# Performance work log

Hardware: AMD Instinct MI355X
Metric: run time of the kernel (lower is better)

The kernel has to match this reference:

```python
"""Hybrid decoder layer with parallel head groups (Hymba-style integration).

One pre-RMSNorm, one combined input projection whose output columns are partitioned
between two token mixers that read the same normalised input:
  A: causal sliding-window grouped-query attention (window 128) with learned per-head
     attention sinks (gpt-oss style), banded 128-query blocks.
  B: causal dilated sliding-window attention (LongNet mixture of dilations): every B head
     evaluates the (window, dilation) patterns (128,1), (512,4), (2048,16). Keys at
     distances 0, d, 2d, ..., window are gathered by stride (sequence regrouped into
     stride-d subsequences) and the three pattern outputs are combined with weights
     proportional to their softmax denominators.
Both mixers use QK-norm and partial rotary (first quarter of head dims, theta 5e5).
Head-group outputs are concatenated and mapped by one output projection, followed by a
pre-RMSNorm squared-ReLU MLP.

Inputs:  x (BATCH, SEQ, D_MODEL) float32, positions (BATCH, SEQ) int32, per-layer
         parameters stacked on a leading DEPTH axis.
Output:  (BATCH, SEQ, D_MODEL).
"""
import jax, jax.numpy as jnp
from jax import lax

D_MODEL = 1024
BATCH = 32
SEQ = 2048
DEPTH = 1

HEAD_DIM = 64
N_HEADS_A = 8
N_KV_HEADS_A = 2
GROUP_A = N_HEADS_A // N_KV_HEADS_A
N_HEADS_B = 8
WINDOW_A = 128
DILATED_PATTERNS = ((128, 1), (512, 4), (2048, 16))
ROPE_THETA = 500000.0
ROPE_DIM = HEAD_DIM // 4
D_FF = 4 * D_MODEL
BLOCK = 128
EPS = 1e-6

WIDTH_QA = N_HEADS_A * HEAD_DIM
WIDTH_KA = N_KV_HEADS_A * HEAD_DIM
WIDTH_B = N_HEADS_B * HEAD_DIM
MIX_WIDTH = WIDTH_QA + WIDTH_B
PROJ_WIDTH = WIDTH_QA + 2 * WIDTH_KA + 3 * WIDTH_B
SPLITS = (WIDTH_QA,
          WIDTH_QA + WIDTH_KA,
          WIDTH_QA + 2 * WIDTH_KA,
          WIDTH_QA + 2 * WIDTH_KA + WIDTH_B,
          WIDTH_QA + 2 * WIDTH_KA + 2 * WIDTH_B)


def rms_norm(t, gain):
    t32 = t.astype(jnp.float32)
    y = t32 * lax.rsqrt(jnp.mean(t32 * t32, axis=-1, keepdims=True) + EPS)
    return (y * gain.astype(jnp.float32)).astype(t.dtype)


def rope_tables(positions):
    inv_freq = ROPE_THETA ** (-(jnp.arange(0, ROPE_DIM, 2, dtype=jnp.float32) / ROPE_DIM))
    ang = positions.astype(jnp.float32)[..., None] * inv_freq
    return jnp.cos(ang)[:, :, None, :], jnp.sin(ang)[:, :, None, :]


def apply_partial_rope(t, cos, sin):
    rot = t[..., :ROPE_DIM].astype(jnp.float32)
    x1, x2 = rot[..., :ROPE_DIM // 2], rot[..., ROPE_DIM // 2:]
    r = jnp.concatenate([x1 * cos - x2 * sin, x2 * cos + x1 * sin], axis=-1)
    return jnp.concatenate([r.astype(t.dtype), t[..., ROPE_DIM:]], axis=-1)


def banded_attention(q, k, v, max_dist, sinks=None):
    """Causal banded attention: query t sees keys s with 0 <= t - s <= max_dist (<= BLOCK).
    q (N, L, Hkv, G, D); k, v (N, L, Hkv, D); sinks (Hkv, G) or None.
    Returns out (N, L, Hkv, G, D) and log-sum-exp of scores (N, L, Hkv, G) (sink excluded)."""
    n, L, hkv, g, dh = q.shape
    nb = -(-L // BLOCK)
    pad = nb * BLOCK - L
    q = jnp.pad(q, ((0, 0), (0, pad), (0, 0), (0, 0), (0, 0)))
    kv_pad = ((0, 0), (BLOCK, pad), (0, 0), (0, 0))
    kb = jnp.pad(k, kv_pad).reshape(n, nb + 1, BLOCK, hkv, dh)
    vb = jnp.pad(v, kv_pad).reshape(n, nb + 1, BLOCK, hkv, dh)
    kw = jnp.concatenate([kb[:, :-1], kb[:, 1:]], axis=2)
    vw = jnp.concatenate([vb[:, :-1], vb[:, 1:]], axis=2)
    qb = q.reshape(n, nb, BLOCK, hkv, g, dh)
    s = jnp.einsum('nbqhgd,nbkhd->nbhgqk', qb, kw,
                   preferred_element_type=jnp.float32) * (dh ** -0.5)
    qi = jnp.arange(BLOCK)[:, None]
    kj = jnp.arange(2 * BLOCK)[None, :]
    dist = BLOCK + qi - kj
    band = (dist >= 0) & (dist <= max_dist)
    blk = jnp.arange(nb)[:, None, None]
    mask = band[None] & ((blk > 0) | (kj[None] >= BLOCK))
    s = jnp.where(mask[:, None, None], s, -jnp.inf)
    m = jnp.max(s, axis=-1)
    if sinks is not None:
        sink = sinks.astype(jnp.float32)[:, :, None]
        m = jnp.maximum(m, sink)
    p = jnp.exp(s - m[..., None])
    den = jnp.sum(p, axis=-1)
    lse = m + jnp.log(den)
    if sinks is not None:
        den = den + jnp.exp(sink - m)
    p = p / den[..., None]
    o = jnp.einsum('nbhgqk,nbkhd->nbqhgd', p.astype(v.dtype), vw)
    o = o.reshape(n, nb * BLOCK, hkv, g, dh)[:, :L]
    lse = jnp.transpose(lse, (0, 1, 4, 2, 3)).reshape(n, nb * BLOCK, hkv, g)[:, :L]
    return o, lse


def dilated_attention(q, k, v):
    """Causal LongNet-style mixture of dilated sliding windows. q, k, v (B, S, H, D)."""
    b, s, h, dh = q.shape
    outs, lses = [], []
    for window, dil in DILATED_PATTERNS:
        sub = s // dil
        def to_sub(t):
            return t.reshape(b, sub, dil, h, dh).transpose(0, 2, 1, 3, 4).reshape(b * dil, sub, h, dh)
        o, lse = banded_attention(to_sub(q)[:, :, :, None], to_sub(k), to_sub(v), window // dil)
        outs.append(o[:, :, :, 0].reshape(b, dil, sub, h, dh).transpose(0, 2, 1, 3, 4).reshape(b, s, h, dh))
        lses.append(lse[..., 0].reshape(b, dil, sub, h).transpose(0, 2, 1, 3).reshape(b, s, h))
    wts = jax.nn.softmax(jnp.stack(lses, axis=0), axis=0)
    out = sum(wts[i][..., None] * outs[i].astype(jnp.float32) for i in range(len(outs)))
    return out.astype(q.dtype)


def setup_inputs(seed: int = 0) -> dict:
    key = jax.random.key(seed)
    ks = jax.random.split(key, 14)
    f32 = jnp.float32
    x = jax.random.normal(ks[0], (BATCH, SEQ, D_MODEL), f32)
    offsets = jax.random.randint(ks[1], (BATCH, 1), 0, 4096, dtype=jnp.int32)
    positions = offsets + jnp.arange(SEQ, dtype=jnp.int32)[None, :]
    gain = lambda k, n: 1.0 + 0.1 * jax.random.normal(k, (DEPTH, n), f32)
    return {
        "x": x,
        "positions": positions,
        "attn_norm_gain": gain(ks[2], D_MODEL),
        "w_in": jax.random.normal(ks[3], (DEPTH, D_MODEL, PROJ_WIDTH), f32) * D_MODEL ** -0.5,
        "q_norm_a": gain(ks[4], HEAD_DIM),
        "k_norm_a": gain(ks[5], HEAD_DIM),
        "sinks_a": 0.5 * jax.random.normal(ks[6], (DEPTH, N_HEADS_A), f32),
        "q_norm_b": gain(ks[7], HEAD_DIM),
        "k_norm_b": gain(ks[8], HEAD_DIM),
        "w_out": jax.random.normal(ks[9], (DEPTH, MIX_WIDTH, D_MODEL), f32) * MIX_WIDTH ** -0.5,
        "mlp_norm_gain": gain(ks[10], D_MODEL),
        "w_up": jax.random.normal(ks[11], (DEPTH, D_MODEL, D_FF), f32) * D_MODEL ** -0.5,
        "w_down": jax.random.normal(ks[12], (DEPTH, D_FF, D_MODEL), f32) * D_FF ** -0.5,
    }


def reference(x, positions, attn_norm_gain, w_in, q_norm_a, k_norm_a, sinks_a,
              q_norm_b, k_norm_b, w_out, mlp_norm_gain, w_up, w_down):
    b, s, _ = x.shape
    cos, sin = rope_tables(positions)
    h = x
    for layer in range(DEPTH):
        hn = rms_norm(h, attn_norm_gain[layer])
        proj = hn @ w_in[layer]
        qa, ka, va, qb, kb, vb = jnp.split(proj, SPLITS, axis=-1)
        qa = qa.reshape(b, s, N_HEADS_A, HEAD_DIM)
        ka = ka.reshape(b, s, N_KV_HEADS_A, HEAD_DIM)
        va = va.reshape(b, s, N_KV_HEADS_A, HEAD_DIM)
        qb = qb.reshape(b, s, N_HEADS_B, HEAD_DIM)
        kb = kb.reshape(b, s, N_HEADS_B, HEAD_DIM)
        vb = vb.reshape(b, s, N_HEADS_B, HEAD_DIM)
        qa = apply_partial_rope(rms_norm(qa, q_norm_a[layer]), cos, sin)
        ka = apply_partial_rope(rms_norm(ka, k_norm_a[layer]), cos, sin)
        qb = apply_partial_rope(rms_norm(qb, q_norm_b[layer]), cos, sin)
        kb = apply_partial_rope(rms_norm(kb, k_norm_b[layer]), cos, sin)
        oa, _ = banded_attention(qa.reshape(b, s, N_KV_HEADS_A, GROUP_A, HEAD_DIM), ka, va,
                                 WINDOW_A - 1, sinks_a[layer].reshape(N_KV_HEADS_A, GROUP_A))
        ob = dilated_attention(qb, kb, vb)
        mix = jnp.concatenate([oa.reshape(b, s, WIDTH_QA), ob.reshape(b, s, WIDTH_B)], axis=-1)
        h = h + mix @ w_out[layer]
        hn = rms_norm(h, mlp_norm_gain[layer])
        h = h + jnp.square(jax.nn.relu(hn @ w_up[layer])) @ w_down[layer]
    return h
```

## Files before the change

### kernel.hip

```cpp
#include <hip/hip_runtime.h>
#include <cstdio>
#include <cstdint>

#ifndef MK_N_LAUNCHES
#define MK_N_LAUNCHES 1
#endif
#ifndef REPEAT_MASK
#define REPEAT_MASK 0
#endif
#ifndef PROBE_MODE
#define PROBE_MODE 0
#endif
#define REP(k) for (int rep_ = 0; rep_ < 1 + ((REPEAT_MASK >> (k)) & 1); ++rep_)

namespace pg8 {
#define PG8_LAS __attribute__((address_space(3)))
typedef unsigned short bf16_t;
typedef short bf16x8 __attribute__((ext_vector_type(8)));
typedef float f32x4 __attribute__((ext_vector_type(4)));
typedef unsigned u32x4 __attribute__((ext_vector_type(4)));
constexpr int BM = 256, BK = 64, HALF = 128, HTB = HALF * BK * 2  , STAGE_BYTES = 8 * HTB, NXCD = 8, WGM = 8;

__host__ __device__ __forceinline__ int lds_byte(int r, int c) { const int st = (r >> 4) * 2 + (c >> 5), rr = r & 15, cc = c & 31, ob = rr * 64 + cc * 2; return st * 1024 + (ob ^ (((ob >> 9) & 1) << 5)); }
__host__ __device__ __forceinline__ void stage_rc(int b, int& R, int& C) { const int st = b / 1024, sb = b % 1024, swz = sb ^ (((sb >> 9) & 1) << 5); R = (st >> 1) * 16 + swz / 64; C = (st & 1) * 32 + (swz % 64) / 2; }
__host__ __device__ __forceinline__ int perm32(int rho) { const int n = rho >> 4, i = rho & 15; return 8 * (i >> 2) + 4 * n + (i & 3); }

struct Unit { int pm, pn; };
struct Gemm { const bf16_t* A; const bf16_t* Bt; int M, N, K; };

struct StaticOrder {
    int nM, nN, nwg, G, c;
    __host__ __device__ void init(int M, int N, int G_, int c_) { nM = M / BM; nN = N / BM; nwg = nM * nN; G = G_; c = c_; }
    __host__ __device__ bool next(int i, Unit& u) const {
        const long L = (long)i * G + c; if (L >= nwg) return false;
        int wgid = (int)L; { const int q = nwg / NXCD, r = nwg % NXCD, xcd = wgid % NXCD, off = wgid / NXCD; wgid = (xcd < r ? xcd * (q + 1) : r * (q + 1) + (xcd - r) * q) + off; }
        const int nig = WGM * nN, gid = wgid / nig, fm = gid * WGM, gsz = (nM - fm) < WGM ? (nM - fm) : WGM;
        u.pm = fm + ((wgid % nig) % gsz); u.pn = (wgid % nig) / gsz; return true;
    }
};

__device__ __forceinline__ unsigned cvt_pk_bf16(float lo, float hi) { unsigned r; asm volatile("v_cvt_pk_bf16_f32 %0, %1, %2" : "=v"(r) : "v"(lo), "v"(hi)); return r; }

constexpr float QK_EPS = 1e-6f;
constexpr float C2 = 0.125f * 1.4426950408889634f;

struct EpiQKV {
    bf16_t* O; int ldc; const float* gqa; const float* gka; const float* gqb; const float* gkb; const float* rope;
    __device__ __forceinline__ void operator()(const f32x4 (&acc)[2][2][4][2], const Unit& u, int wr, int wc, int fr, int fq) const {
        const int pn = u.pn; int mode = 0; const float* g = gqa;
        if (pn < 2) { mode = 1; g = gqa; } else if (pn == 2) { if (wc < 2) { mode = 2; g = gka; } } else if (pn < 5) { mode = 1; g = gqb; } else if (pn < 7) { mode = 2; g = gkb; }
        const int row0 = u.pm * BM + wr * 64 + fr, col0 = pn * BM + wc * 64 + 8 * fq;
        if (mode == 0) {
#pragma unroll
            for (int ai = 0; ai < 2; ++ai)
#pragma unroll
                for (int m = 0; m < 4; ++m) { bf16_t* rowp = O + (size_t)(row0 + ai * HALF + m * 16) * ldc + col0;
#pragma unroll
                    for (int bj = 0; bj < 2; ++bj) { const f32x4 v0 = acc[ai][bj][m][0], v1 = acc[ai][bj][m][1]; u32x4 w;
                        w.x = cvt_pk_bf16(v0[0], v0[1]); w.y = cvt_pk_bf16(v0[2], v0[3]); w.z = cvt_pk_bf16(v1[0], v1[1]); w.w = cvt_pk_bf16(v1[2], v1[3]);
                        *(u32x4*)(rowp + bj * 32) = w; } }
            return;
        }
        f32x4 gv[2][2];
#pragma unroll
        for (int bj = 0; bj < 2; ++bj)
#pragma unroll
            for (int n = 0; n < 2; ++n) gv[bj][n] = *(const f32x4*)(g + 32 * bj + 8 * fq + 4 * n);
        const float sc = (mode == 1) ? C2 : 1.0f;
        const float sgn = (fq == 0) ? -1.0f : 1.0f;
#pragma unroll
        for (int ai = 0; ai < 2; ++ai)
#pragma unroll
            for (int m = 0; m < 4; ++m) {
                const int row = row0 + ai * HALF + m * 16;
                float ss = 0.f;
#pragma unroll
                for (int bj = 0; bj < 2; ++bj)
#pragma unroll
                    for (int n = 0; n < 2; ++n) { const f32x4 x = acc[ai][bj][m][n]; ss += (x[0] * x[0] + x[1] * x[1]) + (x[2] * x[2] + x[3] * x[3]); }
                ss += __shfl_xor(ss, 16); ss += __shfl_xor(ss, 32);
                const float rs = __builtin_amdgcn_rsqf(ss * (1.0f / 64.0f) + QK_EPS);
                f32x4 y[2][2];
#pragma unroll
                for (int bj = 0; bj < 2; ++bj)
#pragma unroll
                    for (int n = 0; n < 2; ++n) y[bj][n] = acc[ai][bj][m][n] * rs * gv[bj][n];
                const f32x4 c0 = *(const f32x4*)(rope + (size_t)row * 16), c1 = *(const f32x4*)(rope + (size_t)row * 16 + 4);
                const f32x4 s0 = *(const f32x4*)(rope + (size_t)row * 16 + 8), s1 = *(const f32x4*)(rope + (size_t)row * 16 + 12);
                f32x4 p0, p1;
#pragma unroll
                for (int e = 0; e < 4; ++e) { p0[e] = __shfl_xor(y[0][0][e], 16); p1[e] = __shfl_xor(y[0][1][e], 16); }
                if (fq < 2) { y[0][0] = y[0][0] * c0 + p0 * s0 * sgn; y[0][1] = y[0][1] * c1 + p1 * s1 * sgn; }
                bf16_t* rowp = O + (size_t)row * ldc + col0;
#pragma unroll
                for (int bj = 0; bj < 2; ++bj) { const f32x4 v0 = y[bj][0] * sc, v1 = y[bj][1] * sc; u32x4 w;
                    w.x = cvt_pk_bf16(v0[0], v0[1]); w.y = cvt_pk_bf16(v0[2], v0[3]); w.z = cvt_pk_bf16(v1[0], v1[1]); w.w = cvt_pk_bf16(v1[2], v1[3]);
                    *(u32x4*)(rowp + bj * 32) = w; }
            }
    }
};

struct EpiOut {
    const float* x; float* h; bf16_t* hb; float* ssp; int ldc;
    __device__ __forceinline__ void operator()(const f32x4 (&acc)[2][2][4][2], const Unit& u, int wr, int wc, int fr, int fq) const {
        const int row0 = u.pm * BM + wr * 64 + fr, col0 = u.pn * BM + wc * 64 + 8 * fq;
#pragma unroll
        for (int ai = 0; ai < 2; ++ai)
#pragma unroll
            for (int m = 0; m < 4; ++m) {
                const int row = row0 + ai * HALF + m * 16; const size_t off = (size_t)row * ldc + col0; float ss = 0.f;
#pragma unroll
                for (int bj = 0; bj < 2; ++bj) {
                    const f32x4 x0 = *(const f32x4*)(x + off + bj * 32), x1 = *(const f32x4*)(x + off + bj * 32 + 4);
                    const f32x4 v0 = acc[ai][bj][m][0] + x0, v1 = acc[ai][bj][m][1] + x1;
                    *(f32x4*)(h + off + bj * 32) = v0; *(f32x4*)(h + off + bj * 32 + 4) = v1;
                    u32x4 w; w.x = cvt_pk_bf16(v0[0], v0[1]); w.y = cvt_pk_bf16(v0[2], v0[3]); w.z = cvt_pk_bf16(v1[0], v1[1]); w.w = cvt_pk_bf16(v1[2], v1[3]);
                    *(u32x4*)(hb + off + bj * 32) = w;
                    ss += (v0[0] * v0[0] + v0[1] * v0[1]) + (v0[2] * v0[2] + v0[3] * v0[3]) + (v1[0] * v1[0] + v1[1] * v1[1]) + (v1[2] * v1[2] + v1[3] * v1[3]);
                }
                ss += __shfl_xor(ss, 16); ss += __shfl_xor(ss, 32);
                if (fq == 0) ssp[(size_t)row * 16 + u.pn * 4 + wc] = ss;
            }
    }
};

struct EpiUp {
    const float* ssp; bf16_t* hid; int ldc; float inv_n, eps;
    __device__ __forceinline__ void operator()(const f32x4 (&acc)[2][2][4][2], const Unit& u, int wr, int wc, int fr, int fq) const {
        const int row0 = u.pm * BM + wr * 64 + fr, col0 = u.pn * BM + wc * 64 + 8 * fq;
#pragma unroll
        for (int ai = 0; ai < 2; ++ai)
#pragma unroll
            for (int m = 0; m < 4; ++m) {
                const int row = row0 + ai * HALF + m * 16;
                const f32x4 a = *(const f32x4*)(ssp + (size_t)row * 16), b = *(const f32x4*)(ssp + (size_t)row * 16 + 4), c = *(const f32x4*)(ssp + (size_t)row * 16 + 8), d = *(const f32x4*)(ssp + (size_t)row * 16 + 12);
                const f32x4 t = (a + b) + (c + d); const float ss = (t[0] + t[1]) + (t[2] + t[3]);
                const float rs = __builtin_amdgcn_rsqf(ss * inv_n + eps);
                bf16_t* rowp = hid + (size_t)row * ldc + col0;
#pragma unroll
                for (int bj = 0; bj < 2; ++bj) { f32x4 v0 = acc[ai][bj][m][0] * rs, v1 = acc[ai][bj][m][1] * rs;
#pragma unroll
                    for (int e = 0; e < 4; ++e) { const float r0 = __builtin_fmaxf(v0[e], 0.f), r1 = __builtin_fmaxf(v1[e], 0.f); v0[e] = r0 * r0; v1[e] = r1 * r1; }
                    u32x4 w; w.x = cvt_pk_bf16(v0[0], v0[1]); w.y = cvt_pk_bf16(v0[2], v0[3]); w.z = cvt_pk_bf16(v1[0], v1[1]); w.w = cvt_pk_bf16(v1[2], v1[3]);
                    *(u32x4*)(rowp + bj * 32) = w; }
            }
    }
};

struct EpiDown {
    float* out; int ldc;
    __device__ __forceinline__ void operator()(const f32x4 (&acc)[2][2][4][2], const Unit& u, int wr, int wc, int fr, int fq) const {
        const int row0 = u.pm * BM + wr * 64 + fr, col0 = u.pn * BM + wc * 64 + 8 * fq;
#pragma unroll
        for (int ai = 0; ai < 2; ++ai)
#pragma unroll
            for (int m = 0; m < 4; ++m) {
                const size_t off = (size_t)(row0 + ai * HALF + m * 16) * ldc + col0;
#pragma unroll
                for (int bj = 0; bj < 2; ++bj) {
                    const f32x4 h0 = *(const f32x4*)(out + off + bj * 32), h1 = *(const f32x4*)(out + off + bj * 32 + 4);
                    *(f32x4*)(out + off + bj * 32) = h0 + acc[ai][bj][m][0]; *(f32x4*)(out + off + bj * 32 + 4) = h1 + acc[ai][bj][m][1];
                }
            }
    }
};

template <class Epi, class Sched, bool ALIGN_EPI>
__device__ __forceinline__ void gemm_phase(PG8_LAS unsigned char* lds, const Gemm g, const Sched& S, const Epi& E) {
    const int tid = threadIdx.x, wid = __builtin_amdgcn_readfirstlane(tid >> 6), lane = tid & 63, wr = wid >> 2, wc = wid & 3, fr = lane & 15, fq = lane >> 4;
    const int K = g.K, nt = K / BK;
    unsigned voffA[2], voffB[2];
#pragma unroll
    for (int i = 0; i < 2; ++i) { int R, C; stage_rc(tid * 16 + i * 8192, R, C); const int Rb = (R >> 5) * 64 + perm32(R & 31);
        voffA[i] = (unsigned)(R * K + C) * 2u; voffB[i] = (unsigned)(Rb * K + C) * 2u; }
    const size_t kstep = (size_t)(BK * 2);
    const size_t hstepA = (size_t)HALF * K * 2;
    const size_t hstepB = (size_t)32 * K * 2;
    const size_t tstep = (size_t)BM * K * 2;
    const unsigned ldsw = (unsigned)wid * 1024u;
    const int aoff = lds_byte(wr * 64 + fr, fq * 8), boff = lds_byte(wc * 32 + fr, fq * 8);
#define PG8_SA(b, h) (((b) * 2 + (h)) * HTB)
#define PG8_SB(b, h) ((4 + (b) * 2 + (h)) * HTB)
#define PG8_STAGE(bufoff, gbase, voff) do { _Pragma("unroll") for (int _i = 0; _i < 2; ++_i) \
        __builtin_amdgcn_global_load_lds((const unsigned*)((const char*)(gbase) + (voff)[_i]), (PG8_LAS unsigned*)(lds + (bufoff) + ldsw + _i * 8192), 16, 0, 0); } while (0)
#define PG8_LDA(dst, b, h) do { _Pragma("unroll") for (int m = 0; m < 4; ++m) _Pragma("unroll") for (int k = 0; k < 2; ++k) dst[m][k] = *(const PG8_LAS bf16x8*)(lds + PG8_SA(b, h) + aoff + m * 2048 + k * 1024); } while (0)
#define PG8_LDB(dst, b, h) do { _Pragma("unroll") for (int n = 0; n < 2; ++n) _Pragma("unroll") for (int k = 0; k < 2; ++k) dst[n][k] = *(const PG8_LAS bf16x8*)(lds + PG8_SB(b, h) + boff + n * 2048 + k * 1024); } while (0)
#define PG8_MMA(ai, bj, At, Bt) do { __builtin_amdgcn_s_setprio(1); _Pragma("unroll") for (int m = 0; m < 4; ++m) _Pragma("unroll") for (int n = 0; n < 2; ++n) _Pragma("unroll") for (int k = 0; k < 2; ++k) \
        acc[ai][bj][m][n] = __builtin_amdgcn_mfma_f32_16x16x32_bf16(Bt[n][k], At[m][k], acc[ai][bj][m][n], 0, 0, 0); __builtin_amdgcn_s_setprio(0); } while (0)
#define PG8_WAIT_V(n) asm volatile("s_waitcnt vmcnt(" #n ")" ::: "memory")
#define PG8_WAIT_L(n) asm volatile("s_waitcnt lgkmcnt(" #n ")" ::: "memory")
#define PG8_BAR __builtin_amdgcn_s_barrier()
#define PG8_SCHED __builtin_amdgcn_sched_barrier(0)
    Unit cur, nxt; int ui = 0;
    if (!S.next(0, cur)) return;
    f32x4 acc[2][2][4][2];
#pragma unroll
    for (int a = 0; a < 2; ++a)
#pragma unroll
        for (int b = 0; b < 2; ++b)
#pragma unroll
            for (int m = 0; m < 4; ++m)
#pragma unroll
                for (int n = 0; n < 2; ++n) acc[a][b][m][n] = (f32x4){0.f, 0.f, 0.f, 0.f};
    bf16x8 At[4][2], B0[2][2], B1[2][2];
    const char* cA = (const char*)g.A + (size_t)cur.pm * tstep; const char* cB = (const char*)g.Bt + (size_t)cur.pn * tstep;
    PG8_STAGE(PG8_SB(0, 0), cB, voffB); PG8_STAGE(PG8_SB(0, 1), cB + hstepB, voffB); PG8_STAGE(PG8_SA(0, 0), cA, voffA); PG8_STAGE(PG8_SA(0, 1), cA + hstepA, voffA);
    if (wr == 1) PG8_BAR;
    PG8_WAIT_V(2); PG8_BAR;
    PG8_STAGE(PG8_SB(1, 0), cB + kstep, voffB); PG8_STAGE(PG8_SA(1, 0), cA + kstep, voffA); PG8_STAGE(PG8_SB(1, 1), cB + hstepB + kstep, voffB);
    PG8_WAIT_V(6); PG8_BAR;
    for (;;) {
        const bool has_next = S.next(ui + 1, nxt);
        const char* nA = has_next ? (const char*)g.A + (size_t)nxt.pm * tstep : cA; const char* nB = has_next ? (const char*)g.Bt + (size_t)nxt.pn * tstep : cB;
        for (int t = 0; t < nt; t += 2) {
            const bool last = (t == nt - 2);
            const char* a1 = cA + (size_t)(t + 1) * kstep;
            const char* a2 = last ? nA : cA + (size_t)(t + 2) * kstep; const char* b2 = last ? nB : cB + (size_t)(t + 2) * kstep;
            const char* a3 = a2 + kstep; const char* b3 = b2 + kstep;
            PG8_LDB(B0, 0, 0); PG8_LDB(B1, 0, 1); PG8_SCHED; PG8_LDA(At, 0, 0); PG8_STAGE(PG8_SA(1, 1), a1 + hstepA, voffA);
            PG8_WAIT_V(8); PG8_WAIT_L(0); PG8_BAR; PG8_MMA(0, 0, At, B0); PG8_MMA(0, 1, At, B1); PG8_BAR; PG8_SCHED;
            PG8_LDA(At, 0, 1); PG8_STAGE(PG8_SB(0, 0), b2, voffB); PG8_STAGE(PG8_SB(0, 1), b2 + hstepB, voffB); PG8_STAGE(PG8_SA(0, 0), a2, voffA);
            PG8_WAIT_V(8); PG8_WAIT_L(0); PG8_BAR; PG8_MMA(1, 0, At, B0); PG8_MMA(1, 1, At, B1); PG8_BAR; PG8_SCHED;
            PG8_LDB(B0, 1, 0); PG8_LDB(B1, 1, 1); PG8_SCHED; PG8_LDA(At, 1, 0); PG8_STAGE(PG8_SA(0, 1), a2 + hstepA, voffA);
            PG8_WAIT_V(8); PG8_WAIT_L(0); PG8_BAR; PG8_MMA(0, 0, At, B0); PG8_MMA(0, 1, At, B1); PG8_BAR; PG8_SCHED;
            PG8_LDA(At, 1, 1); PG8_STAGE(PG8_SB(1, 0), b3, voffB); PG8_STAGE(PG8_SB(1, 1), b3 + hstepB, voffB); PG8_STAGE(PG8_SA(1, 0), a3, voffA);
            PG8_WAIT_V(8); PG8_WAIT_L(0); PG8_BAR; PG8_MMA(1, 0, At, B0); PG8_MMA(1, 1, At, B1); PG8_BAR; PG8_SCHED;
        }
        if constexpr (ALIGN_EPI) { if (wr == 0) PG8_BAR; }
        E(acc, cur, wr, wc, fr, fq);
        if (!has_next) break;
#pragma unroll
        for (int a = 0; a < 2; ++a)
#pragma unroll
            for (int b = 0; b < 2; ++b)
#pragma unroll
                for (int m = 0; m < 4; ++m)
#pragma unroll
                    for (int n = 0; n < 2; ++n) acc[a][b][m][n] = (f32x4){0.f, 0.f, 0.f, 0.f};
        cur = nxt; cA = nA; cB = nB; ++ui;
        if constexpr (ALIGN_EPI) { if (wr == 1) PG8_BAR; }
    }
    PG8_WAIT_V(0);
    if constexpr (!ALIGN_EPI) { if (wr == 0) PG8_BAR; }
// ... 49 lines not shown
#define LDS_WAIT() asm volatile("s_waitcnt lgkmcnt(0)" ::: "memory")
#define VM_WAIT() asm volatile("s_waitcnt vmcnt(0)" ::: "memory")
__device__ __forceinline__ unsigned f2bf(float f) { unsigned u = __builtin_bit_cast(unsigned, f); return (u + 0x7fffu + ((u >> 16) & 1u)) >> 16; }
__device__ __forceinline__ unsigned pk2(float lo, float hi) { return f2bf(lo) | (f2bf(hi) << 16); }
__device__ __forceinline__ float bf_lo(unsigned u) { return __uint_as_float(u << 16); }
__device__ __forceinline__ float bf_hi(unsigned u) { return __uint_as_float(u & 0xffff0000u); }

#define XB_TMO      128
#define XB_XCNT(j)  (256  + 64 * (j))
#define XB_XSUB(j)  (1280 + 64 * (j))
#define XB_XGEN(j)  (2304 + 64 * (j))
#define XB_TOP      3328
#define XB_TOPGEN   3392
#define XCD_BAR_WORDS 3456
#define XB_SPIN_CAP (1u << 18)

__device__ __forceinline__ unsigned xb_ld(unsigned* p)              { return __hip_atomic_load(p, __ATOMIC_RELAXED, __HIP_MEMORY_SCOPE_AGENT); }
__device__ __forceinline__ unsigned xb_add(unsigned* p, unsigned v) { return __hip_atomic_fetch_add(p, v, __ATOMIC_RELAXED, __HIP_MEMORY_SCOPE_AGENT); }
__device__ __forceinline__ unsigned xb_xcc_id() { return (unsigned)__builtin_amdgcn_s_getreg((3 << 11) | 20) & 0xFu; }
#define XB_SPIN(cond, bar) do { unsigned _sp = 0; while (cond) { __builtin_amdgcn_s_sleep(1); \
    if ((++_sp & 255u) == 0u) { if (xb_ld(&(bar)[XB_TMO])) break; if (_sp > XB_SPIN_CAP) { atomicAdd(&(bar)[XB_TMO], 1u); break; } } } } while (0)

struct XcdBarrier { unsigned* bar; unsigned x; volatile LAS unsigned* st; };

__device__ __forceinline__ XcdBarrier xcd_barrier_post(unsigned* bar, volatile LAS unsigned* st) {
    XcdBarrier b; b.bar = bar; b.x = xb_xcc_id(); b.st = st;
    if (threadIdx.x == 0) (void)xb_add(&bar[XB_XCNT(b.x)], 1u);
    return b;
}
__device__ __forceinline__ void xcd_barrier_complete(unsigned* bar, unsigned x, unsigned& nloc, unsigned& nx) {
    const unsigned G = gridDim.x * gridDim.y * gridDim.z;
    unsigned sum, cnt, mine, sp = 0u;
    for (;;) {
        sum = 0u; cnt = 0u; mine = 0u;
#pragma unroll
        for (unsigned j = 0; j < 16; ++j) { const unsigned c = xb_ld(&bar[XB_XCNT(j)]); sum += c; cnt += (c > 0u) ? 1u : 0u; mine = (j == x) ? c : mine; }
        if (sum == G) break;
        __builtin_amdgcn_s_sleep(1);
        if ((++sp & 255u) == 0u) { if (xb_ld(&bar[XB_TMO])) break; if (sp > XB_SPIN_CAP) { atomicAdd(&bar[XB_TMO], 1u); break; } }
    }
    nloc = mine > 0u ? mine : 1u; nx = cnt > 0u ? cnt : 1u;
}
__device__ __forceinline__ void xcd_barrier(const XcdBarrier& b) {
    asm volatile("s_waitcnt vmcnt(0)" ::: "memory");
    __syncthreads();
    if (threadIdx.x == 0) {
        unsigned* bar = b.bar;
        __builtin_amdgcn_s_waitcnt(0);
        unsigned nloc = b.st[0], nx = b.st[1];
        if (nloc == 0u) { xcd_barrier_complete(bar, b.x, nloc, nx); b.st[0] = nloc; b.st[1] = nx; }
        const unsigned old = xb_add(&bar[XB_XSUB(b.x)], 1u);
        const unsigned gen = old / nloc;
        if (old + 1u == (gen + 1u) * nloc) {
            __builtin_amdgcn_fence(__ATOMIC_RELEASE, "agent");
            asm volatile("s_waitcnt vmcnt(0)" ::: "memory");
            const unsigned og = xb_add(&bar[XB_TOP], 1u);
            const unsigned tg = og / nx;
            if (og + 1u == (tg + 1u) * nx) xb_add(&bar[XB_TOPGEN], 1u);
            else XB_SPIN(xb_ld(&bar[XB_TOPGEN]) == tg, bar);
            __builtin_amdgcn_fence(__ATOMIC_ACQUIRE, "agent");
            xb_add(&bar[XB_XGEN(b.x)], 1u);
            asm volatile("s_waitcnt vmcnt(0)" ::: "memory");
        } else {
            XB_SPIN(xb_ld(&bar[XB_XGEN(b.x)]) == gen, bar);
            __builtin_amdgcn_fence(__ATOMIC_ACQUIRE, "agent");
            asm volatile("s_waitcnt vmcnt(0)" ::: "memory");
        }
    }
    __syncthreads();
}

__device__ __forceinline__ float wave_sum(float v) {
#pragma unroll
    for (int o = 1; o < 64; o <<= 1) v += __shfl_xor(v, o);
    return v;
}
__device__ __forceinline__ float wave_max(float v) {
#pragma unroll
    for (int o = 1; o < 64; o <<= 1) v = __builtin_fmaxf(v, __shfl_xor(v, o));
    return v;
}
__device__ __forceinline__ void p0_transpose_item(const float* W, int K, int N, bf16* WT, const float* gk, LAS float* scr, int item, int lane) {
    const int nblk = N / 32, kb = item / nblk, nb = item % nblk, k0 = 64 * kb, n0 = 32 * nb;
#pragma unroll 8
    for (int i = 0; i < 32; ++i) { const int kk = 2 * i + (lane >> 5); float v = W[(size_t)(k0 + kk) * N + n0 + (lane & 31)]; if (gk) v *= gk[k0 + kk]; scr[kk * 33 + (lane & 31)] = v; }
    LDS_WAIT(); asm volatile("" ::: "memory");
    const int c = lane & 7;
#pragma unroll
    for (int j = 0; j < 4; ++j) { const int n = (lane >> 3) + 8 * j; const LAS float* s = scr + (8 * c) * 33 + n;
        v4u o; o.x = pk2(s[0 * 33], s[1 * 33]); o.y = pk2(s[2 * 33], s[3 * 33]); o.z = pk2(s[4 * 33], s[5 * 33]); o.w = pk2(s[6 * 33], s[7 * 33]);
        *(GAS v4u*)(WT + (size_t)(n0 + n) * K + k0 + 8 * c) = o; }
    LDS_WAIT(); asm volatile("" ::: "memory");
}
__device__ __forceinline__ void rms_row_to_bf16(const float* xrow, const float* gain, bf16* orow, int lane) {
    const GAS f32x4* xr = (const GAS f32x4*)xrow + lane; const GAS f32x4* gr = (const GAS f32x4*)gain + lane;
    f32x4 v[4]; float s = 0.f;
#pragma unroll
    for (int j = 0; j < 4; ++j) { v[j] = xr[64 * j]; s += (v[j].x * v[j].x + v[j].y * v[j].y) + (v[j].z * v[j].z + v[j].w * v[j].w); }
    const float rstd = __builtin_amdgcn_rsqf(wave_sum(s) * (1.f / D) + RMS_EPS);
    GAS unsigned long long* o8 = (GAS unsigned long long*)orow + lane;
#pragma unroll
    for (int j = 0; j < 4; ++j) { const f32x4 gg = gr[64 * j]; const f32x4 y = v[j] * rstd * gg;
        o8[64 * j] = (unsigned long long)pk2(y.x, y.y) | ((unsigned long long)pk2(y.z, y.w) << 32); }
}

__device__ __forceinline__ void attn_naive(const bf16* PROJ, bf16* MIX, const float* gqa, const float* gka, const float* gqb, const float* gkb, const float* sinks, int gtid, int nthr) {
    float mqa = 0.f, mka = 0.f, mqb = 0.f, mkb = 0.f;
    for (int d = 0; d < HD; ++d) { mqa = __builtin_fmaxf(mqa, __builtin_fabsf(gqa[d])); mka = __builtin_fmaxf(mka, __builtin_fabsf(gka[d])); mqb = __builtin_fmaxf(mqb, __builtin_fabsf(gqb[d])); mkb = __builtin_fmaxf(mkb, __builtin_fabsf(gkb[d])); }
    const float shiftA = pg8::C2 * 64.f * mqa * mka, shiftB = pg8::C2 * 64.f * mqb * mkb;
    for (long item = gtid; item < (long)M * 16; item += nthr) {
        const int hh = (int)(item / M), m = (int)(item % M), t = m & (SEQ - 1), rowbase = m - t;
        const bool isA = hh < 8; const int h = hh & 7;
        const int qcol = isA ? COL_QA + h * 64 : COL_QB + h * 64, kcol = isA ? COL_KA + (h >> 2) * 64 : COL_KB + h * 64, vcol = isA ? COL_VA + (h >> 2) * 64 : COL_VB + h * 64;
        const float shift = isA ? shiftA : shiftB;
        float q[64], o[64]; float l = 0.f;
        { const v4u* qp = (const v4u*)(PROJ + (size_t)m * NPROJ + qcol);
#pragma unroll
          for (int c = 0; c < 8; ++c) { const v4u u = qp[c]; q[8 * c + 0] = bf_lo(u.x); q[8 * c + 1] = bf_hi(u.x); q[8 * c + 2] = bf_lo(u.y); q[8 * c + 3] = bf_hi(u.y); q[8 * c + 4] = bf_lo(u.z); q[8 * c + 5] = bf_hi(u.z); q[8 * c + 6] = bf_lo(u.w); q[8 * c + 7] = bf_hi(u.w); } }
#pragma unroll
        for (int d = 0; d < 64; ++d) o[d] = 0.f;
#define KEY(srow, wgt) do { const v4u* kp = (const v4u*)(PROJ + (size_t)(rowbase + (srow)) * NPROJ + kcol); float sc = 0.f; \
        _Pragma("unroll") for (int c = 0; c < 8; ++c) { const v4u u = kp[c]; sc += q[8 * c + 0] * bf_lo(u.x) + q[8 * c + 1] * bf_hi(u.x) + q[8 * c + 2] * bf_lo(u.y) + q[8 * c + 3] * bf_hi(u.y) + q[8 * c + 4] * bf_lo(u.z) + q[8 * c + 5] * bf_hi(u.z) + q[8 * c + 6] * bf_lo(u.w) + q[8 * c + 7] * bf_hi(u.w); } \
        const float p = (wgt) * __builtin_amdgcn_exp2f(sc - shift); l += p; const v4u* vp = (const v4u*)(PROJ + (size_t)(rowbase + (srow)) * NPROJ + vcol); \
        _Pragma("unroll") for (int c = 0; c < 8; ++c) { const v4u u = vp[c]; o[8 * c + 0] += p * bf_lo(u.x); o[8 * c + 1] += p * bf_hi(u.x); o[8 * c + 2] += p * bf_lo(u.y); o[8 * c + 3] += p * bf_hi(u.y); o[8 * c + 4] += p * bf_lo(u.z); o[8 * c + 5] += p * bf_hi(u.z); o[8 * c + 6] += p * bf_lo(u.w); o[8 * c + 7] += p * bf_hi(u.w); } } while (0)
        if (isA) {
            for (int dist = 0; dist <= 127 && dist <= t; ++dist) KEY(t - dist, 1.0f);
            l += __builtin_amdgcn_exp2f(sinks[h] * 1.4426950408889634f - shift);
        } else {
            for (int dist = 0; dist <= 128 && dist <= t; ++dist) { const float w = 1.0f + (((dist & 3) == 0) ? 1.0f : 0.0f) + (((dist & 15) == 0) ? 1.0f : 0.0f); KEY(t - dist, w); }
            for (int dist = 132; dist <= 512 && dist <= t; dist += 4) { const float w = 1.0f + (((dist & 15) == 0) ? 1.0f : 0.0f); KEY(t - dist, w); }
            for (int dist = 528; dist <= t; dist += 16) KEY(t - dist, 1.0f);
        }
#undef KEY
        const float rl = 1.0f / l;
        v4u* op = (v4u*)(MIX + (size_t)m * D + hh * 64);
#pragma unroll
        for (int c = 0; c < 8; ++c) { v4u u; u.x = pk2(o[8 * c + 0] * rl, o[8 * c + 1] * rl); u.y = pk2(o[8 * c + 2] * rl, o[8 * c + 3] * rl); u.z = pk2(o[8 * c + 4] * rl, o[8 * c + 5] * rl); u.w = pk2(o[8 * c + 6] * rl, o[8 * c + 7] * rl); op[c] = u; }
    }
}


typedef short a_bf16x8 __attribute__((ext_vector_type(8)));
typedef short a_s16x4 __attribute__((ext_vector_type(4)));
typedef float a_f32x16 __attribute__((ext_vector_type(16)));
typedef float a_f32x2 __attribute__((ext_vector_type(2)));
typedef __bf16 a_bf16x2 __attribute__((ext_vector_type(2)));
__device__ __forceinline__ unsigned a_cvtpk(float lo, float hi) { a_f32x2 v = {lo, hi}; a_bf16x2 b = __builtin_convertvector(v, a_bf16x2); return __builtin_bit_cast(unsigned, b); }
__device__ __forceinline__ a_s16x4 a_vtr(LAS const unsigned char* p) { return __builtin_bit_cast(a_s16x4, __builtin_amdgcn_ds_read_tr16_b64_v4i16((LAS a_s16x4*)p)); }
constexpr int ATT_WLDS = 16384;
constexpr int ATT_STG = 8192, ATT_STG_PITCH = 144;

struct AttnTask { int qrow0, qrs, qcol, kcol, vcol, n1, row1, D01, kt2lo, kt2hi, row2, D02, qstep2, maxd2, orow0, ors, ocol; float shift, sinkterm; };

__device__ __forceinline__ void attn_task(const bf16* __restrict__ PROJ, bf16* __restrict__ MIX, LAS unsigned char* wl, const int lane, const AttnTask& T) {
    const int i = lane & 31, hh = lane >> 5;
    a_bf16x8 qf[4];
    { const bf16* qp = PROJ + (size_t)(T.qrow0 + i * T.qrs) * NPROJ + T.qcol + 8 * hh;
#pragma unroll
      for (int s = 0; s < 4; ++s) qf[s] = *(const a_bf16x8*)(qp + 16 * s); }
    a_f32x16 o0 = {}, o1 = {}; float lsum = 0.f;
    const int Dl1 = T.D01 + i - 4 * hh, Dl2 = T.D02 + T.qstep2 * i - 4 * hh;
    float wg[4];
#pragma unroll
    for (int c = 0; c < 4; ++c) wg[c] = ((Dl1 & 3) == c) ? 1.0f : 0.0f;
    const int nt = T.n1 + (T.kt2hi - T.kt2lo);
    const int klane = i * NPROJ + 8 * hh, vlane = (lane >> 3) * NPROJ + (lane & 7) * 8;
    LAS unsigned char* vw = wl + ((lane & 7) >> 2) * 2048 + (lane >> 3) * 64 + (lane & 3) * 16;
    LAS const unsigned char* tra = wl + (4 * hh + ((lane & 15) >> 2)) * 64 + ((lane >> 4) & 1) * 32 + (lane & 3) * 8;
    a_f32x16 negs;
#pragma unroll
    for (int r = 0; r < 16; ++r) negs[r] = -T.shift;
    v4u kn[4]; v4u vn[4];
#define ATT_LOAD(j) do { const int seg1_ = (j) < T.n1; const int kt_ = seg1_ ? (j) : T.kt2lo + ((j) - T.n1); const int row_ = seg1_ ? T.row1 + 128 * kt_ : T.row2 + 32 * kt_; const int rs_ = seg1_ ? 4 : 1; \
        const bf16* kb_ = PROJ + (size_t)row_ * NPROJ + T.kcol + (size_t)(vlane - (lane & 7) * 8) * rs_ + (lane & 7) * 8; const bf16* vb_ = PROJ + (size_t)row_ * NPROJ + T.vcol + (size_t)(vlane - (lane & 7) * 8) * rs_ + (lane & 7) * 8; \
        _Pragma("unroll") for (int jj = 0; jj < 4; ++jj) kn[jj] = *(const v4u*)(kb_ + (size_t)(8 * jj * rs_) * NPROJ); \
        _Pragma("unroll") for (int jj = 0; jj < 4; ++jj) vn[jj] = *(const v4u*)(vb_ + (size_t)(8 * jj * rs_) * NPROJ); } while (0)
    ATT_LOAD(0);
    for (int j = 0; j < nt; ++j) {
        v4u kr[4]; v4u vr[4];
#pragma unroll
        for (int s = 0; s < 4; ++s) { kr[s] = kn[s]; vr[s] = vn[s]; }
        if (j + 1 < nt) ATT_LOAD(j + 1);
        const bool seg1 = j < T.n1; const int kt = seg1 ? j : T.kt2lo + (j - T.n1);
        const int Dt = (seg1 ? Dl1 : Dl2) - 32 * kt;
        const int D0 = (seg1 ? T.D01 : T.D02) - 32 * kt, qst = seg1 ? 1 : T.qstep2, maxd = seg1 ? 128 : T.maxd2;
        const int dpmin = D0 - 31, dpmax = D0 + 31 * qst;
// ... 206 lines not shown
                if (kind == 0) { a_f32x16 Z = {}; A2_CHAIN(S, Z, ka); }
                else { a_f32x16 C;
                    if (kind == 1) {
#pragma unroll
                        for (int q = 0; q < 16; ++q) C[q] = (A2_OFFQ(q) >= Dt - maxd) ? 0.0f : NINF;
                    } else {
#pragma unroll
                        for (int q = 0; q < 16; ++q) C[q] = (A2_OFFQ(q) <= Dt) ? 0.0f : NINF;
                    }
                    A2_CHAIN(S, C, ka); }
                const int vx0 = v2[0] + tbo, vx1 = v2[1] + tbo, vx2 = v2[2] + tbo, vx3 = v2[3] + tbo;
#define A2_VA2(dh, sp, e) (((dh) ? ((e) ? vx3 : vx2) : ((e) ? vx1 : vx0)) + (sp) * 2048)
                A2_TAIL(S, A2_VA2);
#undef A2_VA2
            }
            }
            if (last && mode != 1) {
                const float ltot = lsum + __shfl_xor(lsum, 32) + (isB ? 0.f : sinkterm);
                const float rl = 1.0f / ltot;
#pragma unroll
                for (int g = 0; g < 4; ++g) {
                    typedef unsigned u32x2_t __attribute__((ext_vector_type(2)));
                    u32x2_t a, b2;
                    a.x = a_cvtpk(o0[4 * g] * rl, o0[4 * g + 1] * rl); a.y = a_cvtpk(o0[4 * g + 2] * rl, o0[4 * g + 3] * rl);
                    b2.x = a_cvtpk(o1[4 * g] * rl, o1[4 * g + 1] * rl); b2.y = a_cvtpk(o1[4 * g + 2] * rl, o1[4 * g + 3] * rl);
                    *(LAS u32x2_t*)(stg + i * ATT_STG_PITCH + (8 * g + 4 * hh) * 2) = a;
                    *(LAS u32x2_t*)(stg + i * ATT_STG_PITCH + (32 + 8 * g + 4 * hh) * 2) = b2;
                }
                const int ocol = isB ? 512 + h * 64 : h * 64;
#pragma unroll
                for (int jj = 0; jj < 4; ++jj) { const int row = jj * 8 + (lane >> 3), ch = lane & 7;
                    const v4u vv = *(LAS const v4u*)(stg + row * ATT_STG_PITCH + ch * 16);
                    if (mode == 0) *(v4u*)(MIX + (size_t)(qrow0 + row * qrs) * D + ocol + ch * 8) = vv; else asm volatile("" :: "v"(vv)); }
            }
            slot = (slot == 2) ? 0 : slot + 1; ri_next(cons);
        }
        A2_WAIT_V(0); __builtin_amdgcn_s_barrier(); asm volatile("" ::: "memory");
#undef A2_ISSUE
    }
#undef A2_WAIT_V
#undef A2_OFFQ
#undef A2_CHAIN
#undef A2_TAIL
}

struct Args { const float* in[13]; float* out; unsigned char* ws; int ph_lo, ph_hi, li, pad; };
__global__ void __launch_bounds__(NWAVES * 64, 2) hymba_fwd(Args args) {
    extern __shared__ __attribute__((aligned(16))) unsigned char lds[];
    LAS unsigned char* L = (LAS unsigned char*)lds;
    volatile LAS unsigned* MISC = (volatile LAS unsigned*)(L + MISC_OFF);
    const int tid = threadIdx.x, lane = tid & 63, wave = __builtin_amdgcn_readfirstlane(tid >> 6);
    const int G = gridDim.x; const int bx = blockIdx.x; const int vcu = (G % 8 == 0) ? (bx % 8) * (G / 8) + bx / 8 : bx;
    unsigned char* ws = args.ws;
    gu32* ctl = (gu32*)(ws + WS_CTL);
    const float* x = args.in[0]; const int* positions = (const int*)args.in[1]; const float* g_attn = args.in[2]; const float* w_in = args.in[3];
    const float* gqa = args.in[4]; const float* gka = args.in[5]; const float* sinks = args.in[6]; const float* gqb = args.in[7]; const float* gkb = args.in[8];
    const float* w_out = args.in[9]; const float* g_mlp = args.in[10]; const float* w_up = args.in[11]; const float* w_dn = args.in[12];
    float* out = args.out;
    bf16* Win_t = (bf16*)(ws + WS_WIN); bf16* Wout_t = (bf16*)(ws + WS_WOUT); bf16* Wup_t = (bf16*)(ws + WS_WUP); bf16* Wdn_t = (bf16*)(ws + WS_WDN);
    float* rope = (float*)(ws + WS_ROPE); float* ssp = (float*)(ws + WS_SS);
    bf16* XN = (bf16*)(ws + WS_XN); bf16* PROJ = (bf16*)(ws + WS_PROJ); bf16* MIXB = (bf16*)(ws + WS_MIX); bf16* HID = (bf16*)(ws + WS_HID);
    for (int u = tid; u < (LDS_BYTES - LDSCTL_OFF) / 4; u += NWAVES * 64) ((LAS unsigned*)(L + LDSCTL_OFF))[u] = 0u;
    __syncthreads();
    const int bli = (N_LAUNCHES == PER_PHASE) ? 0 : args.li;
    XcdBarrier bar; bar.bar = (unsigned*)(ctl + CW_BAR) + bli * XCD_BAR_WORDS; bar.x = 0; bar.st = nullptr;
    if (N_LAUNCHES != PER_PHASE) bar = xcd_barrier_post((unsigned*)(ctl + CW_BAR) + bli * XCD_BAR_WORDS, MISC + 8);
#define GRID_BAR(seam) do { if (N_LAUNCHES == PER_PHASE) { if (tid == 0) __hip_atomic_store(ctl + CW_TMO, 0xBADBA0u | (unsigned)(seam), RLX_AGENT); } else { xcd_barrier(bar); } } while (0)
    const int lo = args.ph_lo, hi = args.ph_hi;
#define IN(k) (lo <= (k) && (k) < hi)
#define BOTH(k) (IN(k) && IN((k) + 1))

    if (IN(0)) { REP(0) {
        LAS float* scr = (LAS float*)(L + RING_OFF + wave * 16384);
        const int gw = vcu * NWAVES + wave, NGW = G * NWAVES;
        constexpr int I_IN = (D / 64) * (NPROJ / 32), I_OUT = (D / 64) * (D / 32), I_UP = (D / 64) * (FF / 32), I_DN = (FF / 64) * (D / 32);
        constexpr int NITEMS = I_IN + I_OUT + I_UP + I_DN;
        for (int it = gw; it < NITEMS; it += NGW) {
            int r = it;
            if (r < I_IN) { p0_transpose_item(w_in, D, NPROJ, Win_t, nullptr, scr, r, lane); continue; } r -= I_IN;
            if (r < I_OUT) { p0_transpose_item(w_out, D, D, Wout_t, nullptr, scr, r, lane); continue; } r -= I_OUT;
            if (r < I_UP) { p0_transpose_item(w_up, D, FF, Wup_t, g_mlp, scr, r, lane); continue; } r -= I_UP;
            p0_transpose_item(w_dn, FF, D, Wdn_t, nullptr, scr, r, lane);
        }
        for (int m = gw; m < M; m += NGW) rms_row_to_bf16(x + (size_t)m * D, g_attn, XN + (size_t)m * D, lane);
        for (int it = gw * 64 + lane; it < M * 8; it += NGW * 64) {
            const int m = it >> 3, i = it & 7;
            const float inv_freq = (i == 0) ? 1.0f : (i == 1) ? 0.193922743f : (i == 2) ? 0.0376060307f : (i == 3) ? 0.00729266461f : (i == 4) ? 0.00141421356f : (i == 5) ? 0.000274248188f : (i == 6) ? 5.3182961e-05f : 1.03133862e-05f;
            const float ang = (float)positions[m] * inv_freq;
            double rev = (double)ang * 0.15915494309189535; rev -= __builtin_floor(rev);
            const float rf = (float)rev;
            rope[(size_t)m * 16 + i] = __builtin_amdgcn_cosf(rf); rope[(size_t)m * 16 + 8 + i] = __builtin_amdgcn_sinf(rf);
        }
        }
        if (BOTH(0)) GRID_BAR(0);
    }
    if (IN(1)) {
        pg8::Gemm g{XN, Win_t, M, NPROJ, D}; pg8::StaticOrder S; S.init(M, NPROJ, G, (int)blockIdx.x);
        pg8::EpiQKV E{PROJ, NPROJ, gqa, gka, gqb, gkb, rope};
        REP(1) pg8::gemm_phase<pg8::EpiQKV, pg8::StaticOrder, true>(L + RING_OFF, g, S, E);
        if (BOTH(1)) GRID_BAR(1);
    }
    if (IN(2)) {
#if defined(NAIVE_ATTN)
        attn_naive(PROJ, MIXB, gqa, gka, gqb, gkb, sinks, vcu * (NWAVES * 64) + tid, G * NWAVES * 64);
#else
#if defined(ATTN_V1)
        REP(2) attn_phase(PROJ, MIXB, gqa, gka, gqb, gkb, sinks, L + RING_OFF, vcu, G, wave, lane);
#else
        REP(2) attn_phase2(PROJ, MIXB, sinks, L + RING_OFF, vcu, G, wave, lane, rep_ == 0 ? 0 : PROBE_MODE);
#endif
#endif
        if (BOTH(2)) GRID_BAR(2);
    }
    if (IN(3)) {
        pg8::Gemm g{MIXB, Wout_t, M, D, D}; pg8::StaticOrder S; S.init(M, D, G, (int)blockIdx.x);
        pg8::EpiOut E{x, out, XN, ssp, D};
        REP(3) pg8::gemm_phase<pg8::EpiOut, pg8::StaticOrder, true>(L + RING_OFF, g, S, E);
        if (BOTH(3)) GRID_BAR(3);
    }
    if (IN(4)) {
        pg8::Gemm g{XN, Wup_t, M, FF, D}; pg8::StaticOrder S; S.init(M, FF, G, (int)blockIdx.x);
        pg8::EpiUp E{ssp, HID, FF, 1.0f / D, RMS_EPS};
        REP(4) pg8::gemm_phase<pg8::EpiUp, pg8::StaticOrder, true>(L + RING_OFF, g, S, E);
        if (BOTH(4)) GRID_BAR(4);
    }
    if (IN(5)) {
        pg8::Gemm g{HID, Wdn_t, M, D, FF}; pg8::StaticOrder S; S.init(M, D, G, (int)blockIdx.x);
        pg8::EpiDown E{out, D};
        pg8::gemm_phase<pg8::EpiDown, pg8::StaticOrder, true>(L + RING_OFF, g, S, E);
    }
#undef IN
#undef BOTH
}

extern "C" void kernel_launch(void* const* d_in, const int* in_sizes, int n_in, void* d_out, int out_size, void* d_ws, size_t ws_size, hipStream_t stream) {
    static int grid = 0;
    if (grid == 0) {
        if (n_in != 13 || in_sizes[0] != M * D || out_size != M * D || ws_size < WS_END) { fprintf(stderr, "kernel_launch: shape/workspace mismatch (n_in %d in0 %d out %d ws %zu); nothing launched\n", n_in, n_in > 0 ? in_sizes[0] : -1, out_size, ws_size); grid = -1; return; }
        int dev = 0, cus = 0, per_cu = 0;
        if (hipGetDevice(&dev) != hipSuccess || hipDeviceGetAttribute(&cus, hipDeviceAttributeMultiprocessorCount, dev) != hipSuccess) { fprintf(stderr, "kernel_launch: device query failed\n"); grid = -1; return; }
        if (hipFuncSetAttribute((const void*)hymba_fwd, hipFuncAttributeMaxDynamicSharedMemorySize, LDS_BYTES) != hipSuccess) { fprintf(stderr, "kernel_launch: hipFuncSetAttribute failed\n"); grid = -1; return; }
        if (hipOccupancyMaxActiveBlocksPerMultiprocessor(&per_cu, (const void*)hymba_fwd, NWAVES * 64, LDS_BYTES) != hipSuccess || per_cu < 1)
            fprintf(stderr, "kernel_launch: note: occupancy query reports %d workgroups per CU\n", per_cu);
        (void)hipGetLastError();
        grid = cus;
    }
    if (grid < 0) return;
    if (hipMemsetAsync((char*)d_ws + WS_CTL, 0, CTL_ZERO_BYTES, stream) != hipSuccess) { fprintf(stderr, "kernel_launch: hipMemsetAsync failed\n"); return; }
    Args a{};
    for (int i = 0; i < 13; ++i) a.in[i] = (const float*)d_in[i];
    a.out = (float*)d_out; a.ws = (unsigned char*)d_ws;
    static_assert(N_LAUNCHES == 1 || N_LAUNCHES == PER_PHASE, "MK_N_LAUNCHES must be 1 or 6");
    for (int li = 0; li < N_LAUNCHES; ++li) {
        a.ph_lo = (N_LAUNCHES == PER_PHASE) ? li : 0; a.ph_hi = (N_LAUNCHES == PER_PHASE) ? li + 1 : PER_PHASE; a.li = li;
        hipLaunchKernelGGL(hymba_fwd, dim3(grid), dim3(NWAVES * 64), LDS_BYTES, stream, a);
        const hipError_t le = hipPeekAtLastError();
        if (le != hipSuccess) { fprintf(stderr, "kernel_launch: launch %d failed: %s\n", li, hipGetErrorName(le)); break; }
    }
}
```

Baseline: 1.803 ms.

## Drop fp32 residual store, reload residual as bf16; batch RMS rows and transposes

```diff
diff --git a/kernel.hip b/kernel.hip
--- a/kernel.hip
+++ b/kernel.hip
@@ -101,7 +101,7 @@
 };
 
 struct EpiOut {
-    const float* x; float* h; bf16_t* hb; float* ssp; int ldc;
+    const float* x; bf16_t* hb; float* ssp; int ldc;
     __device__ __forceinline__ void operator()(const f32x4 (&acc)[2][2][4][2], const Unit& u, int wr, int wc, int fr, int fq) const {
         const int row0 = u.pm * BM + wr * 64 + fr, col0 = u.pn * BM + wc * 64 + 8 * fq;
 #pragma unroll
@@ -113,7 +113,6 @@
                 for (int bj = 0; bj < 2; ++bj) {
                     const f32x4 x0 = *(const f32x4*)(x + off + bj * 32), x1 = *(const f32x4*)(x + off + bj * 32 + 4);
                     const f32x4 v0 = acc[ai][bj][m][0] + x0, v1 = acc[ai][bj][m][1] + x1;
-                    *(f32x4*)(h + off + bj * 32) = v0; *(f32x4*)(h + off + bj * 32 + 4) = v1;
                     u32x4 w; w.x = cvt_pk_bf16(v0[0], v0[1]); w.y = cvt_pk_bf16(v0[2], v0[3]); w.z = cvt_pk_bf16(v1[0], v1[1]); w.w = cvt_pk_bf16(v1[2], v1[3]);
                     *(u32x4*)(hb + off + bj * 32) = w;
                     ss += (v0[0] * v0[0] + v0[1] * v0[1]) + (v0[2] * v0[2] + v0[3] * v0[3]) + (v1[0] * v1[0] + v1[1] * v1[1]) + (v1[2] * v1[2] + v1[3] * v1[3]);
@@ -148,7 +147,7 @@
 };
 
 struct EpiDown {
-    float* out; int ldc;
+    const bf16_t* hb; float* out; int ldc;
     __device__ __forceinline__ void operator()(const f32x4 (&acc)[2][2][4][2], const Unit& u, int wr, int wc, int fr, int fq) const {
         const int row0 = u.pm * BM + wr * 64 + fr, col0 = u.pn * BM + wc * 64 + 8 * fq;
 #pragma unroll
@@ -158,7 +157,9 @@
                 const size_t off = (size_t)(row0 + ai * HALF + m * 16) * ldc + col0;
 #pragma unroll
                 for (int bj = 0; bj < 2; ++bj) {
-                    const f32x4 h0 = *(const f32x4*)(out + off + bj * 32), h1 = *(const f32x4*)(out + off + bj * 32 + 4);
+                    const u32x4 hw = *(const u32x4*)(hb + off + bj * 32);
+                    const f32x4 h0 = {__uint_as_float(hw.x << 16), __uint_as_float(hw.x & 0xffff0000u), __uint_as_float(hw.y << 16), __uint_as_float(hw.y & 0xffff0000u)};
+                    const f32x4 h1 = {__uint_as_float(hw.z << 16), __uint_as_float(hw.z & 0xffff0000u), __uint_as_float(hw.w << 16), __uint_as_float(hw.w & 0xffff0000u)};
                     *(f32x4*)(out + off + bj * 32) = h0 + acc[ai][bj][m][0]; *(f32x4*)(out + off + bj * 32 + 4) = h1 + acc[ai][bj][m][1];
                 }
             }
@@ -374,8 +375,14 @@
 }
 __device__ __forceinline__ void p0_transpose_item(const float* W, int K, int N, bf16* WT, const float* gk, LAS float* scr, int item, int lane) {
     const int nblk = N / 32, kb = item / nblk, nb = item % nblk, k0 = 64 * kb, n0 = 32 * nb;
-#pragma unroll 8
-    for (int i = 0; i < 32; ++i) { const int kk = 2 * i + (lane >> 5); float v = W[(size_t)(k0 + kk) * N + n0 + (lane & 31)]; if (gk) v *= gk[k0 + kk]; scr[kk * 33 + (lane & 31)] = v; }
+    float wv[32];
+#pragma unroll
+    for (int i = 0; i < 32; ++i) wv[i] = W[(size_t)(k0 + 2 * i + (lane >> 5)) * N + n0 + (lane & 31)];
+    if (gk) {
+#pragma unroll
+        for (int i = 0; i < 32; ++i) wv[i] *= gk[k0 + 2 * i + (lane >> 5)]; }
+#pragma unroll
+    for (int i = 0; i < 32; ++i) scr[(2 * i + (lane >> 5)) * 33 + (lane & 31)] = wv[i];
     LDS_WAIT(); asm volatile("" ::: "memory");
     const int c = lane & 7;
 #pragma unroll
@@ -384,16 +391,31 @@
         *(GAS v4u*)(WT + (size_t)(n0 + n) * K + k0 + 8 * c) = o; }
     LDS_WAIT(); asm volatile("" ::: "memory");
 }
-__device__ __forceinline__ void rms_row_to_bf16(const float* xrow, const float* gain, bf16* orow, int lane) {
-    const GAS f32x4* xr = (const GAS f32x4*)xrow + lane; const GAS f32x4* gr = (const GAS f32x4*)gain + lane;
-    f32x4 v[4]; float s = 0.f;
-#pragma unroll
-    for (int j = 0; j < 4; ++j) { v[j] = xr[64 * j]; s += (v[j].x * v[j].x + v[j].y * v[j].y) + (v[j].z * v[j].z + v[j].w * v[j].w); }
-    const float rstd = __builtin_amdgcn_rsqf(wave_sum(s) * (1.f / D) + RMS_EPS);
-    GAS unsigned long long* o8 = (GAS unsigned long long*)orow + lane;
-#pragma unroll
-    for (int j = 0; j < 4; ++j) { const f32x4 gg = gr[64 * j]; const f32x4 y = v[j] * rstd * gg;
-        o8[64 * j] = (unsigned long long)pk2(y.x, y.y) | ((unsigned long long)pk2(y.z, y.w) << 32); }
+template <int NR>
+__device__ __forceinline__ void rms_rows_to_bf16(const float* xrow, const float* gain, bf16* orow, int lane) {
+    f32x4 v[NR][4]; float s[NR];
+#pragma unroll
+    for (int r = 0; r < NR; ++r) { const GAS f32x4* xr = (const GAS f32x4*)(xrow + (size_t)r * D) + lane;
+#pragma unroll
+        for (int j = 0; j < 4; ++j) v[r][j] = __builtin_nontemporal_load(xr + 64 * j); }
+    const GAS f32x4* gr = (const GAS f32x4*)gain + lane;
+    f32x4 gg[4];
+#pragma unroll
+    for (int j = 0; j < 4; ++j) gg[j] = gr[64 * j];
+#pragma unroll
+    for (int r = 0; r < NR; ++r) { s[r] = 0.f;
+#pragma unroll
+        for (int j = 0; j < 4; ++j) s[r] += (v[r][j].x * v[r][j].x + v[r][j].y * v[r][j].y) + (v[r][j].z * v[r][j].z + v[r][j].w * v[r][j].w); }
+#pragma unroll
+    for (int o = 1; o < 64; o <<= 1) {
+#pragma unroll
+        for (int r = 0; r < NR; ++r) s[r] += __shfl_xor(s[r], o); }
+#pragma unroll
+    for (int r = 0; r < NR; ++r) { const float rstd = __builtin_amdgcn_rsqf(s[r] * (1.f / D) + RMS_EPS);
+        GAS unsigned long long* o8 = (GAS unsigned long long*)(orow + (size_t)r * D) + lane;
+#pragma unroll
+        for (int j = 0; j < 4; ++j) { const f32x4 y = v[r][j] * rstd * gg[j];
+            o8[64 * j] = (unsigned long long)pk2(y.x, y.y) | ((unsigned long long)pk2(y.z, y.w) << 32); } }
 }
 
 __device__ __forceinline__ void attn_naive(const bf16* PROJ, bf16* MIX, const float* gqa, const float* gka, const float* gqb, const float* gkb, const float* sinks, int gtid, int nthr) {
@@ -766,7 +788,7 @@
             if (r < I_UP) { p0_transpose_item(w_up, D, FF, Wup_t, g_mlp, scr, r, lane); continue; } r -= I_UP;
             p0_transpose_item(w_dn, FF, D, Wdn_t, nullptr, scr, r, lane);
         }
-        for (int m = gw; m < M; m += NGW) rms_row_to_bf16(x + (size_t)m * D, g_attn, XN + (size_t)m * D, lane);
+        for (int m = gw * 4; m < M; m += NGW * 4) rms_rows_to_bf16<4>(x + (size_t)m * D, g_attn, XN + (size_t)m * D, lane);
         for (int it = gw * 64 + lane; it < M * 8; it += NGW * 64) {
             const int m = it >> 3, i = it & 7;
             const float inv_freq = (i == 0) ? 1.0f : (i == 1) ? 0.193922743f : (i == 2) ? 0.0376060307f : (i == 3) ? 0.00729266461f : (i == 4) ? 0.00141421356f : (i == 5) ? 0.000274248188f : (i == 6) ? 5.3182961e-05f : 1.03133862e-05f;
@@ -798,7 +820,7 @@
     }
     if (IN(3)) {
         pg8::Gemm g{MIXB, Wout_t, M, D, D}; pg8::StaticOrder S; S.init(M, D, G, (int)blockIdx.x);
-        pg8::EpiOut E{x, out, XN, ssp, D};
+        pg8::EpiOut E{x, XN, ssp, D};
         REP(3) pg8::gemm_phase<pg8::EpiOut, pg8::StaticOrder, true>(L + RING_OFF, g, S, E);
         if (BOTH(3)) GRID_BAR(3);
     }
@@ -810,7 +832,7 @@
     }
     if (IN(5)) {
         pg8::Gemm g{HID, Wdn_t, M, D, FF}; pg8::StaticOrder S; S.init(M, D, G, (int)blockIdx.x);
-        pg8::EpiDown E{out, D};
+        pg8::EpiDown E{XN, out, D};
         pg8::gemm_phase<pg8::EpiDown, pg8::StaticOrder, true>(L + RING_OFF, g, S, E);
     }
 #undef IN
```

After: 1.683 ms. 6.6% less time.
